# Kernel optimization log

Measured on AMD Instinct MI355X. Metric: run time of the kernel, lower is better.

The kernel has to match this reference:

```python
import math
import jax, jax.numpy as jnp
from jax import lax
import numpy as np

D_MODEL = 1024
BATCH = 8
SEQ = 2048
DEPTH = 1
DEC_BATCH = 128
DEC_SEQ = 8
PAST_LEN = 16384

D_INNER = 2 * D_MODEL
HEAD_DIM = 64
N_HEADS = D_INNER // HEAD_DIM
N_GROUPS = 8
HEADS_PER_GROUP = N_HEADS // N_GROUPS
D_STATE = 128
CONV_W = 4
CONV_DIM = D_INNER + 2 * N_GROUPS * D_STATE
CHUNK = 128
POOL_DIM = D_MODEL
POOL_WINDOWS = (2, 4, 8, 16)
N_POOL_GROUPS = len(POOL_WINDOWS)
POOL_GC = POOL_DIM // N_POOL_GROUPS
POOL_BUF = max(POOL_WINDOWS) - 1
N_BRANCH = 2
IN_DIM = D_INNER + CONV_DIM + N_HEADS + POOL_DIM + N_BRANCH * D_MODEL
D_FF = 2816
PLE_DIM = 256
EPS = 1e-6


def _rmsnorm(x, g):
    xf = x.astype(jnp.float32)
    y = xf * lax.rsqrt(jnp.mean(xf * xf, axis=-1, keepdims=True) + EPS)
    return (y * g.astype(jnp.float32)).astype(x.dtype)


def _swiglu(u, w_gu, w_down):
    gate, up = jnp.split(u @ w_gu, 2, axis=-1)
    return (jax.nn.silu(gate) * up) @ w_down


def _ssd(x, dt, A, Bm, Cm, h0):
    b, l = x.shape[:2]
    q = min(CHUNK, l)
    nc = -(-l // q)
    pad = nc * q - l
    if pad:
        padw = lambda a: jnp.pad(a, [(0, 0), (0, pad)] + [(0, 0)] * (a.ndim - 2))
        x, dt, Bm, Cm = padw(x), padw(dt), padw(Bm), padw(Cm)
    rs = lambda a: a.reshape((b, nc, q) + a.shape[2:])
    x, dt, Bm, Cm = rs(x), rs(dt), rs(Bm), rs(Cm)
    a_cs = jnp.cumsum(dt * A, axis=2)
    causal = jnp.tril(jnp.ones((q, q), dtype=bool))
    diff = a_cs[:, :, :, None] - a_cs[:, :, None, :]
    decay = jnp.exp(jnp.where(causal[:, :, None, None], diff, -jnp.inf))
    cb = jnp.einsum('bcqgn,bcsgn->bcqsg', Cm, Bm).astype(jnp.float32)
    w_in = cb[..., None] * decay * dt[:, :, None]
    y_diag = jnp.einsum('bcqsgr,bcsgrp->bcqgrp', w_in, x)
    decay_s = jnp.exp(a_cs[:, :, -1:] - a_cs)
    xw = (decay_s * dt)[..., None] * x
    st = jnp.einsum('bcsgn,bcsgrp->bcgrpn', Bm, xw).astype(jnp.float32)
    chunk_decay = jnp.exp(a_cs[:, :, -1])

    def step(h, inp):
        d, s = inp
        return d[..., None, None] * h + s, h

    h_last, h_prev = lax.scan(step, h0.astype(jnp.float32),
                              (jnp.moveaxis(chunk_decay, 1, 0), jnp.moveaxis(st, 1, 0)))
    y_off = jnp.einsum('bcqgn,cbgrpn->bcqgrp', Cm, h_prev) * jnp.exp(a_cs)[..., None]
    y = (y_diag + y_off).reshape((b, nc * q) + x.shape[3:])[:, :l]
    return y, h_last


def _pool(v, prev, pos0):
    l = v.shape[1]
    ext = jnp.concatenate([prev.astype(v.dtype), v], axis=1)
    cs = jnp.cumsum(ext.astype(jnp.float32), axis=1)
    cs = jnp.pad(cs, [(0, 0), (1, 0), (0, 0)])
    t = jnp.arange(l)
    outs = []
    for gi, w in enumerate(POOL_WINDOWS):
        sl = slice(gi * POOL_GC, (gi + 1) * POOL_GC)
        s = cs[:, POOL_BUF + 1:POOL_BUF + 1 + l, sl] - cs[:, POOL_BUF + 1 - w:POOL_BUF + 1 - w + l, sl]
        cnt = jnp.minimum(pos0 + t + 1, w).astype(jnp.float32)
        outs.append(s / cnt[None, :, None])
    mean = jnp.concatenate(outs, axis=-1)
    return (mean - v.astype(jnp.float32)).astype(v.dtype), ext[:, -POOL_BUF:]


def _layer(x, p, ssm0, conv0, pool0, pos0,
           norm_ffn1, w_ffn1_gu, w_ffn1_down, norm_mix, w_in, conv_w, conv_b,
           dt_bias, a_log, d_skip, norm_ssd, w_ssd_out, w_pool_group, pool_scale,
           w_pool_out, w_o, norm_ffn2, w_ffn2_gu, w_ffn2_down, norm_ple, w_ple_gate, w_ple):
    b, l, _ = x.shape
    h = x + 0.5 * _swiglu(_rmsnorm(x, norm_ffn1), w_ffn1_gu, w_ffn1_down)
    u = _rmsnorm(h, norm_mix)
    proj = u @ w_in
    cuts = np.cumsum([D_INNER, CONV_DIM, N_HEADS, POOL_DIM]).tolist()
    z, xbc, dt_raw, v, gates = jnp.split(proj, cuts, axis=-1)
    ext = jnp.concatenate([conv0.astype(xbc.dtype), xbc], axis=1)
    conv = conv_b + sum(ext[:, k:k + l] * conv_w[k] for k in range(CONV_W))
    new_conv = ext[:, -(CONV_W - 1):]
    xbc = jax.nn.silu(conv)
    xs, Bm, Cm = jnp.split(xbc, [D_INNER, D_INNER + N_GROUPS * D_STATE], axis=-1)
    xs = xs.reshape(b, l, N_GROUPS, HEADS_PER_GROUP, HEAD_DIM)
    Bm = Bm.reshape(b, l, N_GROUPS, D_STATE)
    Cm = Cm.reshape(b, l, N_GROUPS, D_STATE)
    dt = jax.nn.softplus(dt_raw.astype(jnp.float32) + dt_bias.astype(jnp.float32))
    dt = dt.reshape(b, l, N_GROUPS, HEADS_PER_GROUP)
    A = -jnp.exp(a_log.astype(jnp.float32)).reshape(N_GROUPS, HEADS_PER_GROUP)
    h0 = ssm0.reshape(b, N_GROUPS, HEADS_PER_GROUP, HEAD_DIM, D_STATE)
    y, h_last = _ssd(xs, dt, A, Bm, Cm, h0)
    y = y + d_skip.reshape(N_GROUPS, HEADS_PER_GROUP)[..., None] * xs
    y = y.reshape(b, l, D_INNER).astype(x.dtype) * jax.nn.silu(z)
    y = _rmsnorm(y.reshape(b, l, N_GROUPS, D_INNER // N_GROUPS),
                 norm_ssd.reshape(N_GROUPS, D_INNER // N_GROUPS)).reshape(b, l, D_INNER)
    a_branch = y @ w_ssd_out
    pooled, new_pool = _pool(v, pool0, pos0)
    pooled = jnp.einsum('blgc,gcd->blgd', pooled.reshape(b, l, N_POOL_GROUPS, POOL_GC), w_pool_group)
    b_branch = (pooled.reshape(b, l, POOL_DIM) * pool_scale) @ w_pool_out
    g = jax.nn.sigmoid(gates.astype(jnp.float32)).reshape(b, l, N_BRANCH, D_MODEL).astype(x.dtype)
    h = h + (g[:, :, 0] * a_branch + g[:, :, 1] * b_branch) @ w_o
    h = h + 0.5 * _swiglu(_rmsnorm(h, norm_ffn2), w_ffn2_gu, w_ffn2_down)
    pg = jax.nn.sigmoid((_rmsnorm(h, norm_ple) @ w_ple_gate).astype(jnp.float32)).astype(x.dtype)
    h = h + pg * (p @ w_ple)
    new_ssm = h_last.reshape(b, N_HEADS, HEAD_DIM, D_STATE).astype(ssm0.dtype)
    return h, new_ssm, new_conv, new_pool


def setup_inputs(seed: int = 0) -> dict:
    key = jax.random.key(seed)
    ks = iter(jax.random.split(key, 48))
    f32 = jnp.float32
    nrm = lambda shape, s: jax.random.normal(next(ks), shape, f32) * s
    gain = lambda shape: 1.0 + nrm(shape, 0.02)
    d = {}
    d['x_prompt'] = nrm((BATCH, SEQ, D_MODEL), 1.0)
    d['x_sample'] = nrm((DEC_BATCH, DEC_SEQ, D_MODEL), 1.0)
    d['state_ssm'] = nrm((DEPTH, DEC_BATCH, N_HEADS, HEAD_DIM, D_STATE), 0.1)
    d['state_conv'] = nrm((DEPTH, DEC_BATCH, CONV_W - 1, CONV_DIM), 1.0)
    d['state_pool'] = nrm((DEPTH, DEC_BATCH, POOL_BUF, POOL_DIM), 1.0)
    d['p_prompt'] = nrm((DEPTH, BATCH, SEQ, PLE_DIM), 1.0)
    d['p_sample'] = nrm((DEPTH, DEC_BATCH, DEC_SEQ, PLE_DIM), 1.0)
    d['norm_ffn1'] = gain((DEPTH, D_MODEL))
    d['w_ffn1_gu'] = nrm((DEPTH, D_MODEL, 2 * D_FF), D_MODEL ** -0.5)
    d['w_ffn1_down'] = nrm((DEPTH, D_FF, D_MODEL), D_FF ** -0.5)
    d['norm_mix'] = gain((DEPTH, D_MODEL))
    d['w_in'] = nrm((DEPTH, D_MODEL, IN_DIM), D_MODEL ** -0.5)
    d['conv_w'] = nrm((DEPTH, CONV_W, CONV_DIM), CONV_W ** -0.5)
    d['conv_b'] = nrm((DEPTH, CONV_DIM), 0.01)
    dt0 = jnp.exp(jax.random.uniform(next(ks), (DEPTH, N_HEADS), f32,
                                     minval=math.log(1e-3), maxval=math.log(1e-1)))
    d['dt_bias'] = dt0 + jnp.log(-jnp.expm1(-dt0))
    d['a_log'] = jnp.log(jax.random.uniform(next(ks), (DEPTH, N_HEADS), f32, minval=1.0, maxval=16.0))
    d['d_skip'] = gain((DEPTH, N_HEADS))
    d['norm_ssd'] = gain((DEPTH, D_INNER))
    d['w_ssd_out'] = nrm((DEPTH, D_INNER, D_MODEL), D_INNER ** -0.5)
    d['w_pool_group'] = nrm((DEPTH, N_POOL_GROUPS, POOL_GC, POOL_GC), POOL_GC ** -0.5)
    d['pool_scale'] = gain((DEPTH, POOL_DIM))
    d['w_pool_out'] = nrm((DEPTH, POOL_DIM, D_MODEL), POOL_DIM ** -0.5)
    d['w_o'] = nrm((DEPTH, D_MODEL, D_MODEL), D_MODEL ** -0.5)
    d['norm_ffn2'] = gain((DEPTH, D_MODEL))
    d['w_ffn2_gu'] = nrm((DEPTH, D_MODEL, 2 * D_FF), D_MODEL ** -0.5)
    d['w_ffn2_down'] = nrm((DEPTH, D_FF, D_MODEL), D_FF ** -0.5)
    d['norm_ple'] = gain((DEPTH, D_MODEL))
    d['w_ple_gate'] = nrm((DEPTH, D_MODEL, D_MODEL), D_MODEL ** -0.5)
    d['w_ple'] = nrm((DEPTH, PLE_DIM, D_MODEL), PLE_DIM ** -0.5)
    d['norm_final'] = gain((D_MODEL,))
    return d


def reference(x_prompt, x_sample, state_ssm, state_conv, state_pool, p_prompt, p_sample,
              norm_ffn1, w_ffn1_gu, w_ffn1_down, norm_mix, w_in, conv_w, conv_b,
              dt_bias, a_log, d_skip, norm_ssd, w_ssd_out, w_pool_group, pool_scale,
              w_pool_out, w_o, norm_ffn2, w_ffn2_gu, w_ffn2_down, norm_ple, w_ple_gate,
              w_ple, norm_final):
    hp, hs = x_prompt, x_sample
    ssm_p, conv_p, pool_p, ssm_s, conv_s, pool_s = [], [], [], [], [], []
    for i in range(DEPTH):
        w = (norm_ffn1[i], w_ffn1_gu[i], w_ffn1_down[i], norm_mix[i], w_in[i], conv_w[i], conv_b[i],
             dt_bias[i], a_log[i], d_skip[i], norm_ssd[i], w_ssd_out[i], w_pool_group[i],
             pool_scale[i], w_pool_out[i], w_o[i], norm_ffn2[i], w_ffn2_gu[i], w_ffn2_down[i],
             norm_ple[i], w_ple_gate[i], w_ple[i])
        z_ssm = jnp.zeros((BATCH, N_HEADS, HEAD_DIM, D_STATE), state_ssm.dtype)
        z_conv = jnp.zeros((BATCH, CONV_W - 1, CONV_DIM), hp.dtype)
        z_pool = jnp.zeros((BATCH, POOL_BUF, POOL_DIM), hp.dtype)
        hp, s1, c1, q1 = _layer(hp, p_prompt[i], z_ssm, z_conv, z_pool, 0, *w)
        hs, s2, c2, q2 = _layer(hs, p_sample[i], state_ssm[i], state_conv[i], state_pool[i], PAST_LEN, *w)
        ssm_p.append(s1); conv_p.append(c1); pool_p.append(q1)
        ssm_s.append(s2); conv_s.append(c2); pool_s.append(q2)
    y_prompt = _rmsnorm(hp, norm_final)
    y_sample = _rmsnorm(hs, norm_final)
    return (y_prompt, y_sample, jnp.stack(ssm_p), jnp.stack(conv_p), jnp.stack(pool_p),
            jnp.stack(ssm_s), jnp.stack(conv_s), jnp.stack(pool_s))
```

## Files before the change

kernel.hip:

```cpp
#include <hip/hip_runtime.h>
#include <cstdio>
#include <cstdint>

#define REP_MASK 0x0
#ifndef MK_MULTI_LAUNCH
#define MK_MULTI_LAUNCH 0
#endif

#define GAS __attribute__((address_space(1)))
#define LAS __attribute__((address_space(3)))
typedef unsigned short bf16_t;
typedef short bf16x8 __attribute__((ext_vector_type(8)));
typedef float f32x4 __attribute__((ext_vector_type(4)));
typedef float f32x2 __attribute__((ext_vector_type(2)));
typedef unsigned u32x4 __attribute__((ext_vector_type(4)));
typedef unsigned u32x2 __attribute__((ext_vector_type(2)));
typedef GAS unsigned gu32;

constexpr int DM = 1024, BATCH = 8, SEQ = 2048, DECB = 128, DECS = 8;
constexpr int MP = BATCH * SEQ, MS = DECB * DECS, M = MP + MS;
constexpr int DI = 2048, HD = 64, NH = 32, NG = 8, HPG = 4, DSTATE = 128, CD = 4096;
constexpr int PD = 1024, PBUF = 15, DFF = 2816, PLE = 256;
constexpr int IN_DIM = 9248, NIN = 9472;
constexpr float EPS = 1e-6f;
// ... 107 lines not shown
                const f32x4 g0 = acc[ai][0][m][0] * r, u0 = acc[ai][1][m][0] * r, g1 = acc[ai][0][m][1] * r, u1 = acc[ai][1][m][1] * r;
                const f32x4 o0 = (f32x4){silu_f(g0[0]) * u0[0], silu_f(g0[1]) * u0[1], silu_f(g0[2]) * u0[2], silu_f(g0[3]) * u0[3]};
                const f32x4 o1 = (f32x4){silu_f(g1[0]) * u1[0], silu_f(g1[1]) * u1[1], silu_f(g1[2]) * u1[2], silu_f(g1[3]) * u1[3]};
                *(GAS u32x4*)(E.obf + (size_t)row * E.ldo + u.pn * HALF + cin) = pack8(o0, o1); }
    } else if (E.kind == EK_RES) {
#pragma unroll
        for (int ai = 0; ai < 2; ++ai)
#pragma unroll
            for (int m = 0; m < 4; ++m) { const int row = rowb + ai * HALF + m * 16;
                float ss = 0.f;
#pragma unroll
                for (int bj = 0; bj < 2; ++bj) { const int col = u.pn * BM + bj * HALF + cin;
                    f32x4 r0, r1;
                    if (E.res_p) { const float* rp = (row < MP) ? E.res_p + (size_t)row * DM : E.res_s + (size_t)(row - MP) * DM; r0 = *(const GAS f32x4*)(rp + col); r1 = *(const GAS f32x4*)(rp + col + 4); }
                    else unpack8(*(const GAS u32x4*)(E.res_bf + (size_t)row * DM + col), r0, r1);
                    const f32x4 h0 = r0 + acc[ai][bj][m][0] * E.coef, h1 = r1 + acc[ai][bj][m][1] * E.coef;
                    *(GAS u32x4*)(E.obf + (size_t)row * DM + col) = pack8(h0, h1);
                    ss += (h0[0] * h0[0] + h0[1] * h0[1]) + (h0[2] * h0[2] + h0[3] * h0[3]) + (h1[0] * h1[0] + h1[1] * h1[1]) + (h1[2] * h1[2] + h1[3] * h1[3]); }
                ss += __shfl_xor(ss, 16); ss += __shfl_xor(ss, 32);
                if (fq == 0) *(GAS float*)(E.stats_out + (size_t)row * 16 + u.pn * 4 + wc) = ss; }
    } else if (E.kind == EK_WIN) {
        const int pn = u.pn;
        if (pn < 8) {
            const int colt = pn * BM + cin;
#pragma unroll
            for (int ai = 0; ai < 2; ++ai)
#pragma unroll
                for (int m = 0; m < 4; ++m) { const int row = rowb + ai * HALF + m * 16; const float r = row_rs(E.stats_in, row);
#pragma unroll
                    for (int bj = 0; bj < 2; ++bj) { f32x4 v0 = acc[ai][bj][m][0] * r, v1 = acc[ai][bj][m][1] * r;
#pragma unroll
                        for (int j = 0; j < 4; ++j) { v0[j] = silu_f(v0[j]); v1[j] = silu_f(v1[j]); }
                        *(GAS u32x4*)(E.Z + (size_t)row * DI + colt + bj * HALF) = pack8(v0, v1); } }
        } else if (pn >= 28 && pn < 36) {
            const int colt = (pn - 28) * BM + cin;
#pragma unroll
            for (int ai = 0; ai < 2; ++ai)
#pragma unroll
                for (int m = 0; m < 4; ++m) { const int row = rowb + ai * HALF + m * 16; const float r = row_rs(E.stats_in, row);
#pragma unroll
                    for (int bj = 0; bj < 2; ++bj) { f32x4 v0 = acc[ai][bj][m][0] * r, v1 = acc[ai][bj][m][1] * r;
#pragma unroll
                        for (int j = 0; j < 4; ++j) { v0[j] = sigm_f(v0[j]); v1[j] = sigm_f(v1[j]); }
                        *(GAS u32x4*)(E.GATES + (size_t)row * (2 * DM) + colt + bj * HALF) = pack8(v0, v1); } }
        } else if (pn < 28) {
            const bool isx = pn < 24; bf16_t* const O = isx ? E.XBC : E.V; const int ldo = isx ? CD : PD; const int colt = (isx ? pn - 8 : pn - 24) * BM + cin;
            const int keep = isx ? 3 : PBUF;
#pragma unroll
            for (int ai = 0; ai < 2; ++ai)
#pragma unroll
                for (int m = 0; m < 4; ++m) { const int row = rowb + ai * HALF + m * 16; const float r = row_rs(E.stats_in, row);
                    float* sp = nullptr;
                    if (row < MP) { const int sb = row >> 11, st = row & (SEQ - 1); if (st >= SEQ - keep) sp = (isx ? E.conv_p : E.pool_p) + ((size_t)sb * keep + (st - (SEQ - keep))) * ldo + colt; }
                    else { const int sb = (row - MP) >> 3, st = (row - MP) & 7; const int si = st - (DECS - keep); if (si >= 0) sp = (isx ? E.conv_s : E.pool_s) + ((size_t)sb * keep + si) * ldo + colt; }
                    bf16_t* hp = nullptr;
                    if (isx && row < MP) { const int st = row & (SEQ - 1), tm = st & 127; if (tm >= 125 && st < SEQ - 3) hp = E.HALO + ((((size_t)(row >> 11) * 16 + (st >> 7) + 1) * 3 + (tm - 125)) * CD) + colt; }
#pragma unroll
                    for (int bj = 0; bj < 2; ++bj) { const f32x4 v0 = acc[ai][bj][m][0] * r, v1 = acc[ai][bj][m][1] * r;
                        const u32x4 pk = pack8(v0, v1);
                        *(GAS u32x4*)(O + (size_t)row * ldo + colt + bj * HALF) = pk;
                        if (hp) *(GAS u32x4*)(hp + bj * HALF) = pk;
                        if (sp) { *(GAS f32x4*)(sp + bj * HALF) = v0; *(GAS f32x4*)(sp + bj * HALF + 4) = v1; } } }
        } else if (wc == 0) {
            const f32x4 b0 = *(const GAS f32x4*)(E.dt_bias + 8 * fq), b1 = *(const GAS f32x4*)(E.dt_bias + 8 * fq + 4);
#pragma unroll
            for (int ai = 0; ai < 2; ++ai)
#pragma unroll
                for (int m = 0; m < 4; ++m) { const int row = rowb + ai * HALF + m * 16; const float r = row_rs(E.stats_in, row);
                    f32x4 v0 = acc[ai][0][m][0] * r + b0, v1 = acc[ai][0][m][1] * r + b1;
#pragma unroll
                    for (int j = 0; j < 4; ++j) { v0[j] = softplus_f(v0[j]); v1[j] = softplus_f(v1[j]); }
                    *(GAS f32x4*)(E.DT + (size_t)row * 32 + 8 * fq) = v0; *(GAS f32x4*)(E.DT + (size_t)row * 32 + 8 * fq + 4) = v1; }
        }
    } else if (E.kind == EK_T1) {
#pragma unroll
        for (int ai = 0; ai < 2; ++ai)
#pragma unroll
            for (int m = 0; m < 4; ++m) { const int row = rowb + ai * HALF + m * 16;
#pragma unroll
                for (int bj = 0; bj < 2; ++bj) { const int col = u.pn * BM + bj * HALF + cin;
                    f32x4 g0, g1; unpack8(*(const GAS u32x4*)(E.gates + (size_t)row * (2 * DM) + col), g0, g1);
                    *(GAS u32x4*)(E.obf + (size_t)row * DM + col) = pack8(g0 * acc[ai][bj][m][0], g1 * acc[ai][bj][m][1]); } }
    } else if (E.kind == EK_MERGE) {
#pragma unroll
        for (int ai = 0; ai < 2; ++ai)
#pragma unroll
            for (int m = 0; m < 4; ++m) { const int row = rowb + ai * HALF + m * 16;
#pragma unroll
                for (int bj = 0; bj < 2; ++bj) { const int col = u.pn * BM + bj * HALF + cin;
                    f32x4 g0, g1; unpack8(*(const GAS u32x4*)(E.gates + (size_t)row * (2 * DM) + DM + col), g0, g1);
                    f32x4 t0, t1; unpack8(*(const GAS u32x4*)(E.res_bf + (size_t)row * DM + col), t0, t1);
                    *(GAS u32x4*)(E.obf + (size_t)row * DM + col) = pack8(t0 + g0 * acc[ai][bj][m][0], t1 + g1 * acc[ai][bj][m][1]); } }
    } else if (E.kind == EK_BF16) {
#pragma unroll
        for (int ai = 0; ai < 2; ++ai)
#pragma unroll
            for (int m = 0; m < 4; ++m) { const int row = rowb + ai * HALF + m * 16;
#pragma unroll
                for (int bj = 0; bj < 2; ++bj) { const int col = u.pn * BM + bj * HALF + cin;
                    *(GAS u32x4*)(E.obf + (size_t)row * E.ldo + col) = pack8(acc[ai][bj][m][0], acc[ai][bj][m][1]); } }
    } else if (E.kind == EK_PLE) {
#pragma unroll
        for (int ai = 0; ai < 2; ++ai)
#pragma unroll
            for (int m = 0; m < 4; ++m) { const int row = rowb + ai * HALF + m * 16; const float r = row_rs(E.stats_in, row);
                float ss = 0.f;
#pragma unroll
                for (int bj = 0; bj < 2; ++bj) { const int col = u.pn * BM + bj * HALF + cin;
                    f32x4 q0, q1; unpack8(*(const GAS u32x4*)(E.q + (size_t)row * DM + col), q0, q1);
                    f32x4 r0, r1; unpack8(*(const GAS u32x4*)(E.res_bf + (size_t)row * DM + col), r0, r1);
                    f32x4 h0, h1;
#pragma unroll
                    for (int j = 0; j < 4; ++j) { h0[j] = r0[j] + sigm_f(acc[ai][bj][m][0][j] * r) * q0[j]; h1[j] = r1[j] + sigm_f(acc[ai][bj][m][1][j] * r) * q1[j]; }
                    *(GAS u32x4*)(E.obf + (size_t)row * DM + col) = pack8(h0, h1);
                    ss += (h0[0] * h0[0] + h0[1] * h0[1]) + (h0[2] * h0[2] + h0[3] * h0[3]) + (h1[0] * h1[0] + h1[1] * h1[1]) + (h1[2] * h1[2] + h1[3] * h1[3]); }
                ss += __shfl_xor(ss, 16); ss += __shfl_xor(ss, 32);
                if (fq == 0) *(GAS float*)(E.stats_out + (size_t)row * 16 + u.pn * 4 + wc) = ss; }
    }
}


__device__ __forceinline__ void epi_seg(const Epi& E, int row, int col, f32x4 v0, f32x4 v1, int lane) {
    if (E.kind == EK_RES) {
        f32x4 r0, r1;
        if (E.res_p) { const float* rp = ((row < MP) ? E.res_p + (size_t)row * DM : E.res_s + (size_t)(row - MP) * DM) + col; r0 = *(const GAS f32x4*)rp; r1 = *(const GAS f32x4*)(rp + 4); }
        else unpack8(*(const GAS u32x4*)(E.res_bf + (size_t)row * DM + col), r0, r1);
        const f32x4 h0 = r0 + v0 * E.coef, h1 = r1 + v1 * E.coef;
        *(GAS u32x4*)(E.obf + (size_t)row * DM + col) = pack8(h0, h1);
        float ss = (h0[0] * h0[0] + h0[1] * h0[1]) + (h0[2] * h0[2] + h0[3] * h0[3]) + (h1[0] * h1[0] + h1[1] * h1[1]) + (h1[2] * h1[2] + h1[3] * h1[3]);
        ss += __shfl_xor(ss, 1); ss += __shfl_xor(ss, 2); ss += __shfl_xor(ss, 4);
        if ((lane & 7) == 0) *(GAS float*)(E.stats_out + (size_t)row * 16 + (col >> 6)) = ss;
    } else if (E.kind == EK_T1) {
        f32x4 g0, g1; unpack8(*(const GAS u32x4*)(E.gates + (size_t)row * (2 * DM) + col), g0, g1);
        *(GAS u32x4*)(E.obf + (size_t)row * DM + col) = pack8(g0 * v0, g1 * v1);
    } else if (E.kind == EK_MERGE) {
        f32x4 g0, g1; unpack8(*(const GAS u32x4*)(E.gates + (size_t)row * (2 * DM) + DM + col), g0, g1);
        f32x4 t0, t1; unpack8(*(const GAS u32x4*)(E.res_bf + (size_t)row * DM + col), t0, t1);
        *(GAS u32x4*)(E.obf + (size_t)row * DM + col) = pack8(t0 + g0 * v0, t1 + g1 * v1);
    } else if (E.kind == EK_BF16) {
        *(GAS u32x4*)(E.obf + (size_t)row * E.ldo + col) = pack8(v0, v1);
    } else if (E.kind == EK_PLE) {
        const float r = row_rs(E.stats_in, row);
        f32x4 q0, q1; unpack8(*(const GAS u32x4*)(E.q + (size_t)row * DM + col), q0, q1);
        f32x4 r0, r1; unpack8(*(const GAS u32x4*)(E.res_bf + (size_t)row * DM + col), r0, r1);
        f32x4 h0, h1;
#pragma unroll
        for (int j = 0; j < 4; ++j) { h0[j] = r0[j] + sigm_f(v0[j] * r) * q0[j]; h1[j] = r1[j] + sigm_f(v1[j] * r) * q1[j]; }
        *(GAS u32x4*)(E.obf + (size_t)row * DM + col) = pack8(h0, h1);
        float ss = (h0[0] * h0[0] + h0[1] * h0[1]) + (h0[2] * h0[2] + h0[3] * h0[3]) + (h1[0] * h1[0] + h1[1] * h1[1]) + (h1[2] * h1[2] + h1[3] * h1[3]);
        ss += __shfl_xor(ss, 1); ss += __shfl_xor(ss, 2); ss += __shfl_xor(ss, 4);
        if ((lane & 7) == 0) *(GAS float*)(E.stats_out + (size_t)row * 16 + (col >> 6)) = ss;
    }
}
__device__ __forceinline__ void small_tile_sum(LAS unsigned char* lds, const bf16_t* A, int lda, const bf16_t* Bt, int K, int r0, int c0, f32x4& v0, f32x4& v1) {
    const int tid = threadIdx.x, wid = __builtin_amdgcn_readfirstlane(tid >> 6), lane = tid & 63, ql = lane & 15, gq = lane >> 4;
    f32x4 acc[4][4];
#pragma unroll
    for (int m = 0; m < 4; ++m)
#pragma unroll
        for (int n = 0; n < 4; ++n) acc[m][n] = (f32x4){0.f, 0.f, 0.f, 0.f};
    const bf16_t* const ap = A + (size_t)(r0 + ql) * lda + 8 * gq + 32 * wid;
    const bf16_t* const bp = Bt + (size_t)(c0 + ql) * K + 8 * gq + 32 * wid;
    const int nst = (K / 32 - wid + 7) / 8;
    bf16x8 af[4][4], bf[4][4];
#pragma unroll
    for (int u = 0; u < 4; ++u) if (u < nst) {
#pragma unroll
        for (int m = 0; m < 4; ++m) { af[u][m] = *(const GAS bf16x8*)(ap + (size_t)(16 * m) * lda + 256 * u); bf[u][m] = *(const GAS bf16x8*)(bp + (size_t)(16 * m) * K + 256 * u); } }
    for (int i = 0; i < nst; i += 4) {
#pragma unroll
        for (int u = 0; u < 4; ++u) if (i + u < nst) {
#pragma unroll
            for (int m = 0; m < 4; ++m)
#pragma unroll
                for (int n = 0; n < 4; ++n) acc[m][n] = __builtin_amdgcn_mfma_f32_16x16x32_bf16(bf[u][n], af[u][m], acc[m][n], 0, 0, 0);
            if (i + u + 4 < nst) {
#pragma unroll
                for (int m = 0; m < 4; ++m) { af[u][m] = *(const GAS bf16x8*)(ap + (size_t)(16 * m) * lda + 256 * (i + u + 4)); bf[u][m] = *(const GAS bf16x8*)(bp + (size_t)(16 * m) * K + 256 * (i + u + 4)); } }
        }
    }
    LAS f32x4* const slab = (LAS f32x4*)(lds + wid * 16384);
#pragma unroll
    for (int m = 0; m < 4; ++m)
#pragma unroll
        for (int n = 0; n < 4; ++n) slab[(16 * m + ql) * 16 + ((4 * n + gq) ^ ql)] = acc[m][n];
    __syncthreads();
    const int rr = 8 * wid + (lane >> 3), ch0 = 2 * (lane & 7);
    v0 = (f32x4){0.f, 0.f, 0.f, 0.f}; v1 = v0;
#pragma unroll
    for (int s8 = 0; s8 < 8; ++s8) { const LAS f32x4* sl = (const LAS f32x4*)(lds + s8 * 16384) + rr * 16; v0 += sl[ch0 ^ (rr & 15)]; v1 += sl[(ch0 + 1) ^ (rr & 15)]; }
    __syncthreads();
}
__device__ __forceinline__ void gemm_small(LAS unsigned char* lds, const Gemm g, const Epi& E, int row_base, int nrows, int G, int c) {
    const int tid = threadIdx.x, wid = __builtin_amdgcn_readfirstlane(tid >> 6), lane = tid & 63;
    const int ntn = g.N / 64, ntiles = (nrows / 64) * ntn;
    for (int v = c; v < ntiles; v += G) {
        const int r0 = row_base + 64 * (v / ntn), c0 = 64 * (v % ntn);
        f32x4 v0, v1; small_tile_sum(lds, g.A, g.lda, g.Bt, g.K, r0, c0, v0, v1);
        epi_seg(E, r0 + 8 * wid + (lane >> 3), c0 + 8 * (lane & 7), v0, v1, lane);
    }
}
struct Gemm2 { const bf16_t* A1; const bf16_t* B1; const bf16_t* A2; const bf16_t* B2; int K1, lda1, K2, lda2, N; };
__device__ __forceinline__ void gemm_small2(LAS unsigned char* lds, const Gemm2 g, const bf16_t* gates, bf16_t* out, int row_base, int nrows, int G, int c) {
    const int tid = threadIdx.x, wid = __builtin_amdgcn_readfirstlane(tid >> 6), lane = tid & 63;
    const int ntn = g.N / 64, ntiles = (nrows / 64) * ntn;
    for (int v = c; v < ntiles; v += G) {
        const int r0 = row_base + 64 * (v / ntn), c0 = 64 * (v % ntn), row = r0 + 8 * wid + (lane >> 3), col = c0 + 8 * (lane & 7);
        f32x4 a0, a1, b0, b1;
        small_tile_sum(lds, g.A1, g.lda1, g.B1, g.K1, r0, c0, a0, a1);
        small_tile_sum(lds, g.A2, g.lda2, g.B2, g.K2, r0, c0, b0, b1);
        f32x4 g00, g01, g10, g11; unpack8(*(const GAS u32x4*)(gates + (size_t)row * (2 * DM) + col), g00, g01); unpack8(*(const GAS u32x4*)(gates + (size_t)row * (2 * DM) + DM + col), g10, g11);
        *(GAS u32x4*)(out + (size_t)row * DM + col) = pack8(g00 * a0 + g10 * b0, g01 * a1 + g11 * b1);
    }
}

__device__ __forceinline__ void gemm_phase(LAS unsigned char* lds, const Gemm g, const StaticOrder& S, const Epi& E) {
    const int tid = threadIdx.x, wid = __builtin_amdgcn_readfirstlane(tid >> 6), lane = tid & 63, wr = wid >> 2, wc = wid & 3, fr = lane & 15, fq = lane >> 4;
    const int K = g.K, nt = K / BK;
    unsigned voffA[2], voffB[2];
#pragma unroll
    for (int i = 0; i < 2; ++i) { int R, C; stage_rc(tid * 16 + i * 8192, R, C); const int Rb = (R & ~31) + perm32(R & 31);
        voffA[i] = (unsigned)(R * g.lda + C) * 2u; voffB[i] = (unsigned)(Rb * K + C) * 2u; }
    const size_t kstep = (size_t)(BK * 2);
    const size_t hstep = (size_t)HALF * K * 2, hstepA = (size_t)HALF * g.lda * 2;
    const size_t tstep = 2 * hstep, tstepA = 2 * hstepA, pnstepA = (size_t)g.a_pn_step * 2;
    const unsigned ldsw = (unsigned)wid * 1024u;
    const int aoff = lds_byte(wr * 64 + fr, fq * 8), boff = lds_byte(wc * 32 + fr, fq * 8);
#define PG8_SA(b, h) (((b) * 2 + (h)) * HTB)
#define PG8_SB(b, h) ((4 + (b) * 2 + (h)) * HTB)
#define PG8_STAGE(bufoff, gbase, voff) do { _Pragma("unroll") for (int _i = 0; _i < 2; ++_i) \
        __builtin_amdgcn_global_load_lds((const unsigned*)((const char*)(gbase) + (voff)[_i]), (LAS unsigned*)(lds + (bufoff) + ldsw + _i * 8192), 16, 0, 0); } while (0)
#define PG8_LDA(dst, b, h) do { _Pragma("unroll") for (int m = 0; m < 4; ++m) _Pragma("unroll") for (int k = 0; k < 2; ++k) dst[m][k] = *(const LAS bf16x8*)(lds + PG8_SA(b, h) + aoff + m * 2048 + k * 1024); } while (0)
#define PG8_LDB(dst, b, h) do { _Pragma("unroll") for (int n = 0; n < 2; ++n) _Pragma("unroll") for (int k = 0; k < 2; ++k) dst[n][k] = *(const LAS bf16x8*)(lds + PG8_SB(b, h) + boff + n * 2048 + k * 1024); } while (0)
#define PG8_MMA(ai, bj, At, Bt) do { __builtin_amdgcn_s_setprio(1); _Pragma("unroll") for (int m = 0; m < 4; ++m) _Pragma("unroll") for (int n = 0; n < 2; ++n) _Pragma("unroll") for (int k = 0; k < 2; ++k) \
        acc[ai][bj][m][n] = __builtin_amdgcn_mfma_f32_16x16x32_bf16(Bt[n][k], At[m][k], acc[ai][bj][m][n], 0, 0, 0); __builtin_amdgcn_s_setprio(0); } while (0)
#define PG8_WAIT_V(n) asm volatile("s_waitcnt vmcnt(" #n ")" ::: "memory")
#define PG8_WAIT_L(n) asm volatile("s_waitcnt lgkmcnt(" #n ")" ::: "memory")
#define PG8_BAR __builtin_amdgcn_s_barrier()
#define PG8_SCHED __builtin_amdgcn_sched_barrier(0)
    Unit cur, nxt; int ui = 0;
    if (!S.next(0, cur)) return;
    f32x4 acc[2][2][4][2];
#pragma unroll
    for (int a = 0; a < 2; ++a)
#pragma unroll
        for (int b = 0; b < 2; ++b)
#pragma unroll
            for (int m = 0; m < 4; ++m)
#pragma unroll
                for (int n = 0; n < 2; ++n) acc[a][b][m][n] = (f32x4){0.f, 0.f, 0.f, 0.f};
    bf16x8 At[4][2], B0[2][2], B1[2][2];
    const char* cA = (const char*)g.A + (size_t)cur.pm * tstepA + (size_t)cur.pn * pnstepA; const char* cB = (const char*)g.Bt + (size_t)cur.pn * tstep;
    PG8_STAGE(PG8_SB(0, 0), cB, voffB); PG8_STAGE(PG8_SB(0, 1), cB + hstep, voffB); PG8_STAGE(PG8_SA(0, 0), cA, voffA); PG8_STAGE(PG8_SA(0, 1), cA + hstepA, voffA);
    if (wr == 1) PG8_BAR;
    PG8_WAIT_V(2); PG8_BAR;
    PG8_STAGE(PG8_SB(1, 0), cB + kstep, voffB); PG8_STAGE(PG8_SA(1, 0), cA + kstep, voffA); PG8_STAGE(PG8_SB(1, 1), cB + hstep + kstep, voffB);
    PG8_WAIT_V(6); PG8_BAR;
    for (;;) {
        const bool has_next = S.next(ui + 1, nxt);
        const char* nA = has_next ? (const char*)g.A + (size_t)nxt.pm * tstepA + (size_t)nxt.pn * pnstepA : cA; const char* nB = has_next ? (const char*)g.Bt + (size_t)nxt.pn * tstep : cB;
        for (int t = 0; t < nt; t += 2) {
            const bool last = (t == nt - 2);
            const char* a1 = cA + (size_t)(t + 1) * kstep;
            const char* a2 = last ? nA : cA + (size_t)(t + 2) * kstep; const char* b2 = last ? nB : cB + (size_t)(t + 2) * kstep;
            const char* a3 = a2 + kstep; const char* b3 = b2 + kstep;
            PG8_LDB(B0, 0, 0); PG8_LDB(B1, 0, 1); PG8_SCHED; PG8_LDA(At, 0, 0); PG8_STAGE(PG8_SA(1, 1), a1 + hstepA, voffA);
            PG8_WAIT_V(8); PG8_WAIT_L(0); PG8_BAR; PG8_MMA(0, 0, At, B0); PG8_MMA(0, 1, At, B1); PG8_BAR; PG8_SCHED;
            PG8_LDA(At, 0, 1); PG8_STAGE(PG8_SB(0, 0), b2, voffB); PG8_STAGE(PG8_SB(0, 1), b2 + hstep, voffB); PG8_STAGE(PG8_SA(0, 0), a2, voffA);
            PG8_WAIT_V(8); PG8_WAIT_L(0); PG8_BAR; PG8_MMA(1, 0, At, B0); PG8_MMA(1, 1, At, B1); PG8_BAR; PG8_SCHED;
            PG8_LDB(B0, 1, 0); PG8_LDB(B1, 1, 1); PG8_SCHED; PG8_LDA(At, 1, 0); PG8_STAGE(PG8_SA(0, 1), a2 + hstepA, voffA);
            PG8_WAIT_V(8); PG8_WAIT_L(0); PG8_BAR; PG8_MMA(0, 0, At, B0); PG8_MMA(0, 1, At, B1); PG8_BAR; PG8_SCHED;
            PG8_LDA(At, 1, 1); PG8_STAGE(PG8_SB(1, 0), b3, voffB); PG8_STAGE(PG8_SB(1, 1), b3 + hstep, voffB); PG8_STAGE(PG8_SA(1, 0), a3, voffA);
            PG8_WAIT_V(8); PG8_WAIT_L(0); PG8_BAR; PG8_MMA(1, 0, At, B0); PG8_MMA(1, 1, At, B1); PG8_BAR; PG8_SCHED;
        }
        if (wr == 0) PG8_BAR;
        epilogue(E, acc, cur, wr, wc, fr, fq);
        if (!has_next) break;
#pragma unroll
        for (int a = 0; a < 2; ++a)
#pragma unroll
            for (int b = 0; b < 2; ++b)
#pragma unroll
                for (int m = 0; m < 4; ++m)
#pragma unroll
                    for (int n = 0; n < 2; ++n) acc[a][b][m][n] = (f32x4){0.f, 0.f, 0.f, 0.f};
        cur = nxt; cA = nA; cB = nB; ++ui;
        if (wr == 1) PG8_BAR;
    }
    PG8_WAIT_V(0);
    PG8_BAR;
#undef PG8_SA
#undef PG8_SB
#undef PG8_STAGE
#undef PG8_LDA
#undef PG8_LDB
#undef PG8_MMA
#undef PG8_WAIT_V
#undef PG8_WAIT_L
#undef PG8_BAR
#undef PG8_SCHED
}

__device__ __forceinline__ void gemm_phase2(LAS unsigned char* lds, const Gemm2 g, const StaticOrder& S, const bf16_t* gates, bf16_t* out) {
    const int tid = threadIdx.x, wid = __builtin_amdgcn_readfirstlane(tid >> 6), lane = tid & 63, wr = wid >> 2, wc = wid & 3, fr = lane & 15, fq = lane >> 4;
    const int nt1 = g.K1 / BK, nt = nt1 + g.K2 / BK;
    int sR[2], sRb[2], sC[2];
#pragma unroll
    for (int i = 0; i < 2; ++i) { int R, C; stage_rc(tid * 16 + i * 8192, R, C); sR[i] = R; sRb[i] = (R & ~31) + perm32(R & 31); sC[i] = C; }
    const size_t kstep = (size_t)(BK * 2);
    const size_t hB1 = (size_t)HALF * g.K1 * 2, hA1 = (size_t)HALF * g.lda1 * 2, hB2 = (size_t)HALF * g.K2 * 2, hA2 = (size_t)HALF * g.lda2 * 2;
    const unsigned ldsw = (unsigned)wid * 1024u;
    const int aoff = lds_byte(wr * 64 + fr, fq * 8), boff = lds_byte(wc * 32 + fr, fq * 8);
#define PG8_SA(b, h) (((b) * 2 + (h)) * HTB)
#define PG8_SB(b, h) ((4 + (b) * 2 + (h)) * HTB)
#define PG8_STAGE_T(bufoff, isA, h, T) do { const int T_ = (T); const bool nx_ = T_ >= nt; const int Tl_ = nx_ ? T_ - nt : T_; const bool s2_ = !nx_ && Tl_ >= nt1; \
        const char* base_ = (isA) ? (s2_ ? cA2 + (size_t)(Tl_ - nt1) * kstep + (h) * hA2 : (nx_ ? nA1 : cA1) + (size_t)Tl_ * kstep + (h) * hA1) \
                                  : (s2_ ? cB2 + (size_t)(Tl_ - nt1) * kstep + (h) * hB2 : (nx_ ? nB1 : cB1) + (size_t)Tl_ * kstep + (h) * hB1); \
        const int ld_ = (isA) ? (s2_ ? g.lda2 : g.lda1) : (s2_ ? g.K2 : g.K1); \
        _Pragma("unroll") for (int _i = 0; _i < 2; ++_i) { const unsigned vo_ = (unsigned)(((isA) ? sR[_i] : sRb[_i]) * ld_ + sC[_i]) * 2u; \
            __builtin_amdgcn_global_load_lds((const unsigned*)(base_ + vo_), (LAS unsigned*)(lds + (bufoff) + ldsw + _i * 8192), 16, 0, 0); } } while (0)
#define PG8_LDA(dst, b, h) do { _Pragma("unroll") for (int m = 0; m < 4; ++m) _Pragma("unroll") for (int k = 0; k < 2; ++k) dst[m][k] = *(const LAS bf16x8*)(lds + PG8_SA(b, h) + aoff + m * 2048 + k * 1024); } while (0)
#define PG8_LDB(dst, b, h) do { _Pragma("unroll") for (int n = 0; n < 2; ++n) _Pragma("unroll") for (int k = 0; k < 2; ++k) dst[n][k] = *(const LAS bf16x8*)(lds + PG8_SB(b, h) + boff + n * 2048 + k * 1024); } while (0)
#define PG8_MMA(ai, bj, At, Bt) do { __builtin_amdgcn_s_setprio(1); _Pragma("unroll") for (int m = 0; m < 4; ++m) _Pragma("unroll") for (int n = 0; n < 2; ++n) _Pragma("unroll") for (int k = 0; k < 2; ++k) \
        acc[ai][bj][m][n] = __builtin_amdgcn_mfma_f32_16x16x32_bf16(Bt[n][k], At[m][k], acc[ai][bj][m][n], 0, 0, 0); __builtin_amdgcn_s_setprio(0); } while (0)
#define PG8_WAIT_V(n) asm volatile("s_waitcnt vmcnt(" #n ")" ::: "memory")
#define PG8_WAIT_L(n) asm volatile("s_waitcnt lgkmcnt(" #n ")" ::: "memory")
#define PG8_BAR __builtin_amdgcn_s_barrier()
#define PG8_SCHED __builtin_amdgcn_sched_barrier(0)
    Unit cur, nxt; int ui = 0;
    if (!S.next(0, cur)) return;
    f32x4 acc[2][2][4][2];
#pragma unroll
    for (int a = 0; a < 2; ++a)
#pragma unroll
        for (int b = 0; b < 2; ++b)
#pragma unroll
            for (int m = 0; m < 4; ++m)
#pragma unroll
                for (int n = 0; n < 2; ++n) acc[a][b][m][n] = (f32x4){0.f, 0.f, 0.f, 0.f};
    bf16x8 At[4][2], B0[2][2], B1[2][2];
    const char* cA1 = (const char*)g.A1 + (size_t)cur.pm * 2 * hA1; const char* cB1 = (const char*)g.B1 + (size_t)cur.pn * 2 * hB1;
    const char* cA2 = (const char*)g.A2 + (size_t)cur.pm * 2 * hA2; const char* cB2 = (const char*)g.B2 + (size_t)cur.pn * 2 * hB2;
    const char* nA1 = cA1; const char* nB1 = cB1;
// ... 945 lines not shown
```

Baseline: 1.553 ms.

## Rework small-tile GEMM to stage K-slices through LDS with async loads

The small 64x64 GEMM tile previously had each of the 8 waves cover a separate K-slice, loading operands straight from global memory into registers and then summing the 8 partial tiles in LDS. It now stages 128-wide K chunks of A and B into a 4-deep LDS ring buffer using global_load_lds, with XOR-swizzled addressing and manual vmcnt waits. Each wave owns a 16x32 output sub-tile, so the 8-way cross-wave reduction goes away and operand rows are shared across waves. The cost is a barrier on every K step and a different load schedule, and the code relies on K being a multiple of 128 and on a perm32 row mapping for B.

```diff
diff --git a/kernel.hip b/kernel.hip
--- a/kernel.hip
+++ b/kernel.hip
@@ -283,43 +283,42 @@
         if ((lane & 7) == 0) *(GAS float*)(E.stats_out + (size_t)row * 16 + (col >> 6)) = ss;
     }
 }
+__device__ __forceinline__ int sw_off(int row, int ch) { return 256 * row + 16 * (ch ^ (((row & 3) << 2) | ((row >> 2) & 3))); }
 __device__ __forceinline__ void small_tile_sum(LAS unsigned char* lds, const bf16_t* A, int lda, const bf16_t* Bt, int K, int r0, int c0, f32x4& v0, f32x4& v1) {
-    const int tid = threadIdx.x, wid = __builtin_amdgcn_readfirstlane(tid >> 6), lane = tid & 63, ql = lane & 15, gq = lane >> 4;
-    f32x4 acc[4][4];
-#pragma unroll
-    for (int m = 0; m < 4; ++m)
-#pragma unroll
-        for (int n = 0; n < 4; ++n) acc[m][n] = (f32x4){0.f, 0.f, 0.f, 0.f};
-    const bf16_t* const ap = A + (size_t)(r0 + ql) * lda + 8 * gq + 32 * wid;
-    const bf16_t* const bp = Bt + (size_t)(c0 + ql) * K + 8 * gq + 32 * wid;
-    const int nst = (K / 32 - wid + 7) / 8;
-    bf16x8 af[4][4], bf[4][4];
-#pragma unroll
-    for (int u = 0; u < 4; ++u) if (u < nst) {
-#pragma unroll
-        for (int m = 0; m < 4; ++m) { af[u][m] = *(const GAS bf16x8*)(ap + (size_t)(16 * m) * lda + 256 * u); bf[u][m] = *(const GAS bf16x8*)(bp + (size_t)(16 * m) * K + 256 * u); } }
-    for (int i = 0; i < nst; i += 4) {
-#pragma unroll
-        for (int u = 0; u < 4; ++u) if (i + u < nst) {
-#pragma unroll
-            for (int m = 0; m < 4; ++m)
-#pragma unroll
-                for (int n = 0; n < 4; ++n) acc[m][n] = __builtin_amdgcn_mfma_f32_16x16x32_bf16(bf[u][n], af[u][m], acc[m][n], 0, 0, 0);
-            if (i + u + 4 < nst) {
-#pragma unroll
-                for (int m = 0; m < 4; ++m) { af[u][m] = *(const GAS bf16x8*)(ap + (size_t)(16 * m) * lda + 256 * (i + u + 4)); bf[u][m] = *(const GAS bf16x8*)(bp + (size_t)(16 * m) * K + 256 * (i + u + 4)); } }
-        }
-    }
-    LAS f32x4* const slab = (LAS f32x4*)(lds + wid * 16384);
-#pragma unroll
-    for (int m = 0; m < 4; ++m)
-#pragma unroll
-        for (int n = 0; n < 4; ++n) slab[(16 * m + ql) * 16 + ((4 * n + gq) ^ ql)] = acc[m][n];
+    const int tid = threadIdx.x, wid = __builtin_amdgcn_readfirstlane(tid >> 6), lane = tid & 63, ql = lane & 15, gq = lane >> 4, mw = wid >> 1, nh = wid & 1;
+    const int nst = K / 128;
+    const char* src[4]; int dst[4];
+#pragma unroll
+    for (int i = 0; i < 4; ++i) { const int p = 4 * wid + i, isB = p >> 4, row = 4 * (p & 15) + (lane >> 4), cs = lane & 15, ch = cs ^ (((row & 3) << 2) | ((row >> 2) & 3));
+        src[i] = isB ? (const char*)(Bt + (size_t)(c0 + (row & ~31) + perm32(row & 31)) * K + 8 * ch) : (const char*)(A + (size_t)(r0 + row) * lda + 8 * ch);
+        dst[i] = isB * 16384 + 1024 * (p & 15); }
+#define ST_ISSUE(st) do { _Pragma("unroll") for (int _i = 0; _i < 4; ++_i) \
+        __builtin_amdgcn_global_load_lds((const unsigned*)(src[_i] + (size_t)(st) * 256), (LAS unsigned*)(lds + ((st) & 3) * 32768 + dst[_i]), 16, 0, 0); } while (0)
+    f32x4 acc0 = (f32x4){0.f, 0.f, 0.f, 0.f}, acc1 = acc0;
+    int aoff[4], boff0[4], boff1[4];
+#pragma unroll
+    for (int ks = 0; ks < 4; ++ks) { aoff[ks] = sw_off(16 * mw + ql, 4 * ks + gq); boff0[ks] = 16384 + sw_off(32 * nh + ql, 4 * ks + gq); boff1[ks] = 16384 + sw_off(32 * nh + 16 + ql, 4 * ks + gq); }
+    ST_ISSUE(0); if (nst > 1) ST_ISSUE(1); if (nst > 2) ST_ISSUE(2);
+    for (int t = 0; t < nst; ++t) {
+        const int ahead = (nst - 1 - t) < 2 ? (nst - 1 - t) : 2;
+        if (ahead == 2) asm volatile("s_waitcnt vmcnt(8)" ::: "memory"); else if (ahead == 1) asm volatile("s_waitcnt vmcnt(4)" ::: "memory"); else asm volatile("s_waitcnt vmcnt(0)" ::: "memory");
+        __builtin_amdgcn_s_barrier(); asm volatile("" ::: "memory");
+        if (t + 3 < nst) ST_ISSUE(t + 3);
+        const LAS unsigned char* const sl = lds + (t & 3) * 32768;
+#pragma unroll
+        for (int ks = 0; ks < 4; ++ks) {
+            const bf16x8 af = *(const LAS bf16x8*)(sl + aoff[ks]), b0 = *(const LAS bf16x8*)(sl + boff0[ks]), b1 = *(const LAS bf16x8*)(sl + boff1[ks]);
+            acc0 = __builtin_amdgcn_mfma_f32_16x16x32_bf16(b0, af, acc0, 0, 0, 0); acc1 = __builtin_amdgcn_mfma_f32_16x16x32_bf16(b1, af, acc1, 0, 0, 0);
+        }
+        asm volatile("s_waitcnt lgkmcnt(0)" ::: "memory");
+    }
+#undef ST_ISSUE
+    __syncthreads();
+    LAS f32x4* const tile = (LAS f32x4*)lds;
+    { const int row = 16 * mw + ql, chb = 8 * nh + 2 * gq; tile[row * 16 + (chb ^ (row & 15))] = acc0; tile[row * 16 + ((chb + 1) ^ (row & 15))] = acc1; }
     __syncthreads();
     const int rr = 8 * wid + (lane >> 3), ch0 = 2 * (lane & 7);
-    v0 = (f32x4){0.f, 0.f, 0.f, 0.f}; v1 = v0;
-#pragma unroll
-    for (int s8 = 0; s8 < 8; ++s8) { const LAS f32x4* sl = (const LAS f32x4*)(lds + s8 * 16384) + rr * 16; v0 += sl[ch0 ^ (rr & 15)]; v1 += sl[(ch0 + 1) ^ (rr & 15)]; }
+    v0 = tile[rr * 16 + (ch0 ^ (rr & 15))]; v1 = tile[rr * 16 + ((ch0 + 1) ^ (rr & 15))];
     __syncthreads();
 }
 __device__ __forceinline__ void gemm_small(LAS unsigned char* lds, const Gemm g, const Epi& E, int row_base, int nrows, int G, int c) {
```

Result: faster. 1.508 ms (-2.9%).
